# Optimization experiments

Measured on AMD Instinct MI355X. Metric: run time of the kernel, lower is better.

Reference implementation:

```python
import math
import jax
import jax.numpy as jnp
from jax import lax

D_MODEL = 2048
BATCH = 4
SEQ = 4096
DEPTH = 2

GRID_W = 64
CTX_LEN = 256
BRANCH_W = D_MODEL // 2
N_BRANCH = 3
MLA_NOPE = 128
MLA_ROPE = 64
MLA_V = 128
MLA_HEADS = BRANCH_W // MLA_V
MLA_Q_LORA = 512
MLA_KV_LORA = 512
ROPE_THETA = 10000.0
Q_BLOCK = 128
RWKV_HEAD = 64
RWKV_HEADS = BRANCH_W // RWKV_HEAD
RWKV_W = BRANCH_W
RWKV_DECAY_LORA = 64
RWKV_A_LORA = 64
RWKV_GATE_LORA = 160
RWKV_CONV = 3
RWKV_GN_EPS = 64e-5
L2_EPS = 1e-12
S5_WIDTH = BRANCH_W
S5_GROUP = 16
S5_GROUPS = S5_WIDTH // S5_GROUP
S5_STATE = 64
S5_DT_MIN = 1e-3
S5_DT_MAX = 1e-1
D_FF = 4 * D_MODEL
NORM_EPS = 1e-6
IN_SPLITS = (MLA_Q_LORA, MLA_KV_LORA, MLA_ROPE,
             RWKV_W, RWKV_W, RWKV_W,
             RWKV_DECAY_LORA, RWKV_DECAY_LORA, RWKV_A_LORA, RWKV_A_LORA, RWKV_GATE_LORA,
             S5_WIDTH, N_BRANCH * D_MODEL)
N_IN = sum(IN_SPLITS)


def rms_norm(x, g, eps=NORM_EPS):
    xf = x.astype(jnp.float32)
    y = xf * lax.rsqrt(jnp.mean(xf * xf, axis=-1, keepdims=True) + eps)
    return (y * g.astype(jnp.float32)).astype(x.dtype)


def modulate(h, shift, scale):
    return h * (1.0 + scale) + shift


def split_cols(z):
    out, start = [], 0
    for n in IN_SPLITS:
        out.append(z[..., start:start + n])
        start += n
    return out


def axial_rope_tables(rows, dtype):
    row = jnp.repeat(jnp.arange(rows, dtype=jnp.float32), GRID_W)
    col = jnp.tile(jnp.arange(GRID_W, dtype=jnp.float32), rows)
    n_freq = MLA_ROPE // 4
    inv = ROPE_THETA ** (-jnp.arange(n_freq, dtype=jnp.float32) / n_freq)
    ang = jnp.concatenate([row[:, None] * inv, col[:, None] * inv], axis=-1)
    return jnp.cos(ang).astype(dtype), jnp.sin(ang).astype(dtype)


def apply_rope(x, cos, sin):
    cos = cos[None, :, None, :]
    sin = sin[None, :, None, :]
    x1, x2 = jnp.split(x, 2, axis=-1)
    return jnp.concatenate([x1 * cos - x2 * sin, x1 * sin + x2 * cos], axis=-1)


def mla_queries(cq, q_lora_g, w_uq, qn_nope_g, qn_rope_g, rope):
    b, t, _ = cq.shape
    q = (rms_norm(cq, q_lora_g) @ w_uq).reshape(b, t, MLA_HEADS, MLA_NOPE + MLA_ROPE)
    q_nope = rms_norm(q[..., :MLA_NOPE], qn_nope_g)
    q_rope = rms_norm(q[..., MLA_NOPE:], qn_rope_g)
    if rope is not None:
        q_rope = apply_rope(q_rope, rope[0], rope[1])
    return jnp.concatenate([q_nope, q_rope], axis=-1)


def mla_keys_values(ckv, kr, kv_lora_g, w_ukv, kn_nope_g, kn_rope_g, rope):
    b, t, _ = ckv.shape
    kv = (rms_norm(ckv, kv_lora_g) @ w_ukv).reshape(b, t, MLA_HEADS, MLA_NOPE + MLA_V)
    k_nope = rms_norm(kv[..., :MLA_NOPE], kn_nope_g)
    k_rope = rms_norm(kr, kn_rope_g)[:, :, None, :]
    if rope is not None:
        k_rope = apply_rope(k_rope, rope[0], rope[1])
    k = jnp.concatenate([k_nope, jnp.broadcast_to(k_rope, (b, t, MLA_HEADS, MLA_ROPE))], axis=-1)
    return k, kv[..., MLA_NOPE:]


def softmax_attend(q, k, v):
    s = jnp.einsum('bqhd,bkhd->bhqk', q, k).astype(jnp.float32) * (1.0 / math.sqrt(q.shape[-1]))
    p = jax.nn.softmax(s, axis=-1).astype(v.dtype)
    return jnp.einsum('bhqk,bkhd->bqhd', p, v)


def blocked_attend(q, k, v):
    b, t, h, d = q.shape
    nb = t // Q_BLOCK
    qb = q.reshape(b, nb, Q_BLOCK, h, d).transpose(1, 0, 2, 3, 4)
    o = lax.map(lambda qi: softmax_attend(qi, k, v), qb)
    return o.transpose(1, 0, 2, 3, 4).reshape(b, t, h * v.shape[-1])


def centred_dwconv(x, w):
    return lax.conv_general_dilated(x, w[:, None, :].astype(x.dtype), window_strides=(1,), padding='SAME',
                                    dimension_numbers=('NWC', 'WIO', 'NWC'), feature_group_count=x.shape[-1])


def rwkv7_scan(r, decay, k, v, kk, a, s0, reverse, readout):
    f32 = jnp.float32
    xs = [jnp.swapaxes(z, 0, 1).astype(f32) for z in (r, decay, k, v, kk, a)]

    def step(S, inp):
        r_t, w_t, k_t, v_t, kk_t, a_t = inp
        sa = jnp.einsum('bhij,bhj->bhi', S, -kk_t)
        S = (S * w_t[:, :, None, :] + sa[..., None] * (kk_t * a_t)[:, :, None, :]
             + v_t[..., None] * k_t[:, :, None, :])
        y = jnp.einsum('bhij,bhj->bhi', S, r_t) if readout else None
        return S, y

    s, ys = lax.scan(step, s0, xs, reverse=reverse)
    return (jnp.swapaxes(ys, 0, 1) if readout else None), s


def rwkv_branch(r, k, v, wd, ad, gd, conv_w, w0, w2, a0, a2, g2, k_k, k_a, r_k, ln_g, ln_b, s0, readout):
    b, t, _ = r.shape
    heads = lambda z: z.reshape(b, t, RWKV_HEADS, RWKV_HEAD)
    r, k, v = jnp.split(centred_dwconv(jnp.concatenate([r, k, v], axis=-1), conv_w), 3, axis=-1)
    kk = heads(k * k_k).astype(jnp.float32)
    kk = kk * lax.rsqrt(jnp.sum(kk * kk, axis=-1, keepdims=True) + L2_EPS)
    ys, states, k_reps = [], [], []
    for d in range(2):
        w_log = -jax.nn.softplus(-(w0[d] + jnp.tanh(wd[d]) @ w2[d])) - 0.5
        decay = jnp.exp(-jnp.exp(w_log))
        a = jax.nn.sigmoid(a0[d] + ad[d] @ a2[d])
        k_rep = heads(k * (1.0 + (a - 1.0) * k_a))
        y, s = rwkv7_scan(heads(r), heads(decay), k_rep, heads(v), kk, heads(a), s0[d], d == 1, readout)
        ys.append(y)
        states.append(s)
        k_reps.append(k_rep)
    if not readout:
        return None, states
    y = ys[0] + ys[1]
    mu = jnp.mean(y, axis=-1, keepdims=True)
    var = jnp.mean(jnp.square(y - mu), axis=-1, keepdims=True)
    yn = ((y - mu) * lax.rsqrt(var + RWKV_GN_EPS)).reshape(b, t, RWKV_W) * ln_g + ln_b
    k_bonus = 0.5 * (k_reps[0] + k_reps[1])
    bonus = (jnp.sum(heads(r) * k_bonus * r_k, axis=-1, keepdims=True) * heads(v)).reshape(b, t, RWKV_W)
    out = (yn + bonus) * (jax.nn.sigmoid(gd) @ g2)
    return out.astype(r.dtype), states


def s5_discretise(lam_re, lam_im, log_dt, b_re, b_im):
    f32 = jnp.float32
    lam_re, lam_im, b_re, b_im = (z.astype(f32) for z in (lam_re, lam_im, b_re, b_im))
    dt = jnp.exp(log_dt.astype(f32))[:, None]
    mag = jnp.exp(lam_re * dt)
    a_re = mag * jnp.cos(lam_im * dt)
    a_im = mag * jnp.sin(lam_im * dt)
    den = lam_re * lam_re + lam_im * lam_im
    q_re = ((a_re - 1.0) * lam_re + a_im * lam_im) / den
    q_im = (a_im * lam_re - (a_re - 1.0) * lam_im) / den
    bb_re = q_re[..., None] * b_re - q_im[..., None] * b_im
    bb_im = q_re[..., None] * b_im + q_im[..., None] * b_re
    return a_re, a_im, bb_re, bb_im


def complex_linear_combine(e1, e2):
    a1r, a1i, b1r, b1i = e1
    a2r, a2i, b2r, b2i = e2
    return (a2r * a1r - a2i * a1i, a2r * a1i + a2i * a1r,
            a2r * b1r - a2i * b1i + b2r, a2r * b1i + a2i * b1r + b2i)


def s5_states(u, a_re, a_im, bb_re, bb_im, h0, reverse):
    bu_re = jnp.einsum('gpi,tbgi->tbgp', bb_re, u)
    bu_im = jnp.einsum('gpi,tbgi->tbgp', bb_im, u)
    if h0 is not None:
        h0_re, h0_im = h0
        first = -1 if reverse else 0
        bu_re = bu_re.at[first].add(a_re * h0_re - a_im * h0_im)
        bu_im = bu_im.at[first].add(a_re * h0_im + a_im * h0_re)
    t = u.shape[0]
    a_re_t = jnp.broadcast_to(a_re, (t, 1) + a_re.shape)
    a_im_t = jnp.broadcast_to(a_im, (t, 1) + a_im.shape)
    _, _, h_re, h_im = lax.associative_scan(complex_linear_combine, (a_re_t, a_im_t, bu_re, bu_im),
                                            reverse=reverse, axis=0)
    return h_re, h_im


def s5_branch(u, lam_re, lam_im, log_dt, b_re, b_im, c_re, c_im, d_skip, glu_w, glu_b, h0, readout):
    b, t, _ = u.shape
    f32 = jnp.float32
    ut = jnp.swapaxes(u, 0, 1).astype(f32).reshape(t, b, S5_GROUPS, S5_GROUP)
    ys, finals = [], []
    for d in range(2):
        rev = d == 1
        a_re, a_im, bb_re, bb_im = s5_discretise(lam_re[d], lam_im[d], log_dt[d], b_re[d], b_im[d])
        h_re, h_im = s5_states(ut, a_re, a_im, bb_re, bb_im, None if h0 is None else h0[d], rev)
        fin = 0 if rev else -1
        finals.append((h_re[fin], h_im[fin]))
        if readout:
            ys.append(jnp.einsum('gip,tbgp->tbgi', c_re[d].astype(f32), h_re)
                      - jnp.einsum('gip,tbgp->tbgi', c_im[d].astype(f32), h_im))
    if not readout:
        return None, finals
    y = jnp.swapaxes(ys[0] + ys[1], 0, 1).reshape(b, t, S5_WIDTH) + d_skip * u.astype(f32)
    z = jax.nn.gelu(y)
    out = z * jax.nn.sigmoid(z @ glu_w.astype(f32) + glu_b)
    return out.astype(u.dtype), finals


def gated_merge(gate_logits, branches, w_branch, w_out):
    b, t, _ = gate_logits.shape
    gates = jax.nn.sigmoid(gate_logits).reshape(b, t, N_BRANCH, D_MODEL)
    proj = jnp.einsum('btnc,ncd->btnd', jnp.stack(branches, axis=2), w_branch)
    return jnp.einsum('btnd,btnd->btd', gates, proj) @ w_out


def sq_relu_mlp(h, w1, w2):
    return jnp.square(jax.nn.relu(h @ w1)) @ w2


def setup_inputs(seed: int = 0) -> dict:
    key = jax.random.key(seed)
    ks = iter(jax.random.split(key, 48))
    f32 = jnp.float32
    L, D = DEPTH, D_MODEL

    def nrm(shape, scale):
        return scale * jax.random.normal(next(ks), shape, f32)

    def gain(shape):
        return 1.0 + nrm(shape, 0.02)

    n_frac = jnp.arange(RWKV_W, dtype=f32) / (RWKV_W - 1)
# ... rest of the reference not shown
```

## Files before the change

### kernel.hip

```cpp
#include <hip/hip_runtime.h>
#include <hip/hip_cooperative_groups.h>
#include <stdint.h>
#include <cstdio>
namespace cg = cooperative_groups;

#ifndef MULTI_LAUNCH
#define MULTI_LAUNCH 0
#endif

typedef unsigned short bf16;
using bf16x8 = __attribute__((ext_vector_type(8))) short;
using f32x4 = __attribute__((ext_vector_type(4))) float;
using f32x16 = __attribute__((ext_vector_type(16))) float;

#define DEV __device__ __forceinline__
constexpr int NT = 512, NW = 8;

constexpr int DM = 2048, ML = 16384, MC = 1024, MT = 17408, NIN = 11744, DFF = 8192, NKEY = 4352;
constexpr int C_CQ = 0, C_CKV = 512, C_KR = 1024, C_R = 1088, C_WD = 4160, C_AD = 4288, C_GD = 4416, C_U = 4576, C_GATE = 5600;

constexpr size_t OW_IN = 0;
constexpr size_t OW_UQ = OW_IN + (size_t)NIN * 2048;
constexpr size_t OW_UKV = OW_UQ + 1536 * 512;
constexpr size_t OW_W2 = OW_UKV + 2048 * 512;
constexpr size_t OW_A2 = OW_W2 + 2 * 1024 * 64;
constexpr size_t OW_G2 = OW_A2 + 2 * 1024 * 64;
constexpr size_t OW_GLU = OW_G2 + 1024 * 192;
constexpr size_t OW_BR = OW_GLU + 1024 * 1024;
constexpr size_t OW_OUT = OW_BR + (size_t)3 * 2048 * 1024;
constexpr size_t OW_M1 = OW_OUT + (size_t)2048 * 2048;
constexpr size_t OW_M2 = OW_M1 + (size_t)8192 * 2048;
constexpr size_t OW_END = OW_M2 + (size_t)8192 * 2048;

constexpr size_t SZ1K = (size_t)MT * 1024 * 2;
constexpr size_t B_WB = 0;
constexpr size_t B_HB = B_WB + OW_END * 2;
constexpr size_t B_ZB = B_HB + (size_t)MT * 2048 * 2;
constexpr size_t B_QB = B_ZB + (size_t)MT * NIN * 2;
constexpr size_t B_KN = B_QB + (size_t)MT * 1536 * 2;
constexpr size_t B_VT = B_KN + SZ1K;
constexpr size_t B_KR = B_VT + SZ1K;
constexpr size_t B_AF = B_KR + (size_t)MT * 64 * 2;
constexpr size_t B_AB = B_AF + SZ1K;
constexpr size_t B_GB = B_AB + SZ1K;
constexpr size_t B_SY = B_GB + SZ1K;
constexpr size_t B_XC = B_SY + SZ1K;
constexpr size_t B_MOD = B_XC + (size_t)MC * 2048 * 4;
constexpr size_t B_CNT = B_MOD + (size_t)2 * 5 * 12288 * 4;
constexpr size_t B_FLG = B_CNT + 256;
constexpr size_t B_END = B_FLG + 4096;

struct Params {
  const float* in[42];
  float* out;
  char* ws;
};

typedef __attribute__((ext_vector_type(2))) __bf16 hbf2;
DEV bf16 f2bf(float f) {
  __bf16 h = (__bf16)f;
  return *(unsigned short*)&h;
}
DEV float bf2f(bf16 h) { return __uint_as_float(((uint32_t)h) << 16); }
DEV uint32_t pack2(float a, float b) {
  hbf2 v;
  v[0] = (__bf16)a;
  v[1] = (__bf16)b;
  return *(uint32_t*)&v;
}
DEV float wsum(float v) {
#pragma unroll
  for (int o = 32; o > 0; o >>= 1) v += __shfl_xor(v, o);
  return v;
}
DEV float dpp_xor1(float v) {
  int i = __float_as_int(v);
  return __int_as_float(__builtin_amdgcn_update_dpp(0, i, 0xB1, 0xF, 0xF, true));
}
DEV float dpp_xor2(float v) {
  int i = __float_as_int(v);
  return __int_as_float(__builtin_amdgcn_update_dpp(0, i, 0x4E, 0xF, 0xF, true));
}
DEV float dpp_rmirror(float v) {
  int i = __float_as_int(v);
  return __int_as_float(__builtin_amdgcn_update_dpp(0, i, 0x140, 0xF, 0xF, true));
}
DEV float dpp_hmirror0(float v) {
  int i = __float_as_int(v);
  return __int_as_float(__builtin_amdgcn_update_dpp(0, i, 0x141, 0xF, 0xF, true));
}
DEV float wsum_fast(float v) {
  v += dpp_xor1(v);
  v += dpp_xor2(v);
  v += dpp_hmirror0(v);
  v += dpp_rmirror(v);
  v += __shfl_xor(v, 16);
  v += __shfl_xor(v, 32);
  return v;
}
DEV float sigmoidf_(float x) { return __builtin_amdgcn_rcpf(1.f + __expf(-x)); }

DEV void phase_mod(int tidv, int bidv, const Params& p, char* smem) {
  float* s_in = (float*)smem;
  float* red = s_in + 5 * 2048;
  float* mod = (float*)(p.ws + B_MOD);
  for (int i = tidv; i < 5 * 2048; i += NT) {
    int r = i >> 11, k = i & 2047;
    float v = r < 4 ? p.in[1][r * 2048 + k] : p.in[3][k];
    s_in[i] = v / (1.f + expf(-v));
  }
  __syncthreads();
  int kg = tidv >> 6, c = tidv & 63;
  for (int task = bidv; task < 2 * 192; task += gridDim.x) {
    int l = task / 192, n = (task % 192) * 64 + c;
    const float* w = p.in[4] + (size_t)l * 2048 * 12288 + n;
    float a0 = 0, a1 = 0, a2 = 0, a3 = 0, a4 = 0;
    int kb = kg * 256;
#pragma unroll 8
    for (int k = 0; k < 256; k++) {
      float wv = w[(size_t)(kb + k) * 12288];
      a0 += s_in[kb + k] * wv;
      a1 += s_in[2048 + kb + k] * wv;
      a2 += s_in[4096 + kb + k] * wv;
      a3 += s_in[6144 + kb + k] * wv;
      a4 += s_in[8192 + kb + k] * wv;
    }
    red[(kg * 5 + 0) * 64 + c] = a0;
    red[(kg * 5 + 1) * 64 + c] = a1;
    red[(kg * 5 + 2) * 64 + c] = a2;
    red[(kg * 5 + 3) * 64 + c] = a3;
    red[(kg * 5 + 4) * 64 + c] = a4;
    __syncthreads();
    if (kg == 0) {
      float bias = p.in[5][l * 12288 + n];
#pragma unroll
      for (int r = 0; r < 5; r++) {
        float v = 0.f;
#pragma unroll
        for (int g = 0; g < 8; g++) v += red[(g * 5 + r) * 64 + c];
        mod[(size_t)(l * 5 + r) * 12288 + n] = v + bias;
      }
    }
    __syncthreads();
  }
}

DEV void convT(int tidv, int bidv, const float* __restrict__ src, bf16* __restrict__ dst, int K, int N, const float* __restrict__ gain, char* smem, int dK = 0) {
  if (dK == 0) dK = K;
  float* t = (float*)smem;
  const int tk = (K + 63) >> 6, tn = (N + 63) >> 6, ntile = tk * tn;
  const int kk = tidv >> 4, n4 = (tidv & 15) * 4;
  float4 c0 = {0.f, 0.f, 0.f, 0.f}, c1 = {0.f, 0.f, 0.f, 0.f};
#define CV_LOAD(TILE)                                                                      \
  {                                                                                        \
    const int k0_ = ((TILE) / tn) * 64, n0_ = ((TILE) % tn) * 64;                          \
    c0 = float4{0.f, 0.f, 0.f, 0.f}; c1 = c0;                                              \
    if (n0_ + n4 < N) {                                                                    \
      if (k0_ + kk < K) { c0 = *(const float4*)(src + (size_t)(k0_ + kk) * N + n0_ + n4);  \
        if (gain) { float g = gain[k0_ + kk]; c0.x *= g; c0.y *= g; c0.z *= g; c0.w *= g; } }          \
      if (k0_ + kk + 32 < K) { c1 = *(const float4*)(src + (size_t)(k0_ + kk + 32) * N + n0_ + n4);    \
        if (gain) { float g = gain[k0_ + kk + 32]; c1.x *= g; c1.y *= g; c1.z *= g; c1.w *= g; } }     \
    }                                                                                      \
  }
  if (bidv < ntile) CV_LOAD(bidv)
  for (int tile = bidv; tile < ntile; tile += gridDim.x) {
    int k0 = (tile / tn) * 64, n0 = (tile % tn) * 64;
    __syncthreads();
    t[kk * 65 + n4 + 0] = c0.x; t[kk * 65 + n4 + 1] = c0.y; t[kk * 65 + n4 + 2] = c0.z; t[kk * 65 + n4 + 3] = c0.w;
    t[(kk + 32) * 65 + n4 + 0] = c1.x; t[(kk + 32) * 65 + n4 + 1] = c1.y; t[(kk + 32) * 65 + n4 + 2] = c1.z; t[(kk + 32) * 65 + n4 + 3] = c1.w;
    __syncthreads();
    if (tile + (int)gridDim.x < ntile) CV_LOAD(tile + (int)gridDim.x)
    {
      int c = tidv;
      int nn = c >> 3, kc = c & 7;
      if (n0 + nn < N && k0 + kc * 8 < dK) {
        uint4 o;
        o.x = pack2(t[(kc * 8 + 0) * 65 + nn], t[(kc * 8 + 1) * 65 + nn]);
        o.y = pack2(t[(kc * 8 + 2) * 65 + nn], t[(kc * 8 + 3) * 65 + nn]);
        o.z = pack2(t[(kc * 8 + 4) * 65 + nn], t[(kc * 8 + 5) * 65 + nn]);
        o.w = pack2(t[(kc * 8 + 6) * 65 + nn], t[(kc * 8 + 7) * 65 + nn]);
        *(uint4*)(dst + (size_t)(n0 + nn) * dK + k0 + kc * 8) = o;
      }
    }
  }
#undef CV_LOAD
}

DEV void phase_convw(int tidv, int bidv, const Params& p, int l, char* smem) {
  bf16* wb = (bf16*)(p.ws + B_WB);
  convT(tidv, bidv, p.in[8] + (size_t)l * 2048 * NIN, wb + OW_IN, 2048, NIN, nullptr, smem);
  convT(tidv, bidv, p.in[40] + (size_t)l * 2048 * 8192, wb + OW_M1, 2048, 8192, nullptr, smem);
  convT(tidv, bidv, p.in[41] + (size_t)l * 8192 * 2048, wb + OW_M2, 8192, 2048, nullptr, smem);
  for (int n = 0; n < 3; n++)
    convT(tidv, bidv, p.in[38] + (size_t)(l * 3 + n) * 1024 * 2048, wb + OW_BR + (size_t)n * 2048 * 1024, 1024, 2048, nullptr, smem);
  convT(tidv, bidv, p.in[39] + (size_t)l * 2048 * 2048, wb + OW_OUT, 2048, 2048, nullptr, smem);
  convT(tidv, bidv, p.in[11] + (size_t)l * 512 * 1536, wb + OW_UQ, 512, 1536, p.in[9] + l * 512, smem);
  convT(tidv, bidv, p.in[12] + (size_t)l * 512 * 2048, wb + OW_UKV, 512, 2048, p.in[10] + l * 512, smem);
  convT(tidv, bidv, p.in[36] + (size_t)l * 1024 * 1024, wb + OW_GLU, 1024, 1024, nullptr, smem);
  for (int d = 0; d < 2; d++) {
    convT(tidv, bidv, p.in[19] + (size_t)(l * 2 + d) * 64 * 1024, wb + OW_W2 + (size_t)d * 65536, 64, 1024, nullptr, smem);
    convT(tidv, bidv, p.in[21] + (size_t)(l * 2 + d) * 64 * 1024, wb + OW_A2 + (size_t)d * 65536, 64, 1024, nullptr, smem);
  }
  convT(tidv, bidv, p.in[22] + (size_t)l * 160 * 1024, wb + OW_G2, 160, 1024, nullptr, smem, 192);
}

DEV void phase_norm(int tidv, int bidv, const float* xlat, const float* xctx, const float* g, const float* mod, int shOff, int scOff, bf16* H, int nrows) {
  int wave = tidv >> 6, lane = tidv & 63;
  for (int row = bidv * NW + wave; row < nrows; row += gridDim.x * NW) {
    const float* x = row < ML ? xlat + (size_t)row * 2048 : xctx + (size_t)(row - ML) * 2048;
    int b = row < ML ? (row >> 12) : 4;
    const float* sh = mod + b * 12288 + shOff;
    const float* sc = mod + b * 12288 + scOff;
    float4 v[8];
    float ss = 0.f;
#pragma unroll
    for (int i = 0; i < 8; i++) {
      v[i] = *(const float4*)(x + i * 256 + lane * 4);
      ss += v[i].x * v[i].x + v[i].y * v[i].y + v[i].z * v[i].z + v[i].w * v[i].w;
    }
    ss = wsum_fast(ss);
    float rinv = rsqrtf(ss * (1.f / 2048.f) + 1e-6f);
#pragma unroll
    for (int i = 0; i < 8; i++) {
      int c = i * 256 + lane * 4;
      float4 g4 = *(const float4*)(g + c), s4 = *(const float4*)(sc + c), h4 = *(const float4*)(sh + c);
      float y0 = v[i].x * rinv * g4.x * (1.f + s4.x) + h4.x;
      float y1 = v[i].y * rinv * g4.y * (1.f + s4.y) + h4.y;
      float y2 = v[i].z * rinv * g4.z * (1.f + s4.z) + h4.z;
      float y3 = v[i].w * rinv * g4.w * (1.f + s4.w) + h4.w;
      uint2 o;
      o.x = pack2(y0, y1);
      o.y = pack2(y2, y3);
      *(uint2*)(H + (size_t)row * 2048 + c) = o;
    }
  }
}

constexpr int LDT = 72;
constexpr int GA_BYTES = 256 * LDT * 2;
constexpr int GSTAGE = 512 * LDT * 2;
constexpr int SM_RINV = 2 * GSTAGE;
constexpr int SM_ITEM = SM_RINV + 1024;
constexpr int LDS_BYTES = SM_ITEM + 16;
DEV float sumsq8(uint4 r) {
  float s = 0.f, x;
  x = bf2f((bf16)(r.x & 0xffff)); s += x * x; x = bf2f((bf16)(r.x >> 16)); s += x * x;
  x = bf2f((bf16)(r.y & 0xffff)); s += x * x; x = bf2f((bf16)(r.y >> 16)); s += x * x;
  x = bf2f((bf16)(r.z & 0xffff)); s += x * x; x = bf2f((bf16)(r.z >> 16)); s += x * x;
  x = bf2f((bf16)(r.w & 0xffff)); s += x * x; x = bf2f((bf16)(r.w >> 16)); s += x * x;
  return s;
}

template <bool ROWNORM>
DEV void gemm_mainloop(int tidv, int bidv, const bf16* __restrict__ A, int lda, bool amap, const bf16* __restrict__ Bt, int K, int N, int m0, int n0,
                       char* smem, f32x16 (&acc)[4][2]) {
  float* srinv = (float*)(smem + SM_RINV);
  const int tid = tidv, lane = tid & 63, wave = tid >> 6;
  const int wm = wave >> 2, wn = wave & 3;
  const int lr = tid >> 3, kc = tid & 7;
  const char* abase = (const char*)(A + (size_t)m0 * lda);
  const char* bbase = (const char*)(Bt + (size_t)n0 * K);
  const uint32_t voa = (uint32_t)(lr * lda + kc * 8) * 2u;
  const uint32_t astep = (uint32_t)(64 * lda) * 2u;
  const uint32_t vob0 = (uint32_t)(lr * K + kc * 8) * 2u;
  const uint32_t bstep = (uint32_t)(64 * K) * 2u;
  const uint32_t lds_st = (uint32_t)(lr * LDT + kc * 8) * 2u;
  const int nk = K >> 6;
  uint4 xa0, xa1, xa2, xa3, xb0, xb1, xb2, xb3;
#define G_LOAD(KT)                                                         \
  {                                                                        \
    const int k0_ = (KT) << 6;                                             \
    const int ka_ = amap ? ((k0_ >> 7) * 192 + (k0_ & 127)) : k0_;         \
    xa0 = *(const uint4*)(abase + (size_t)ka_ * 2 + voa);                  \
    xa1 = *(const uint4*)(abase + (size_t)ka_ * 2 + astep + voa);          \
    xa2 = *(const uint4*)(abase + (size_t)ka_ * 2 + 2 * astep + voa);      \
    xa3 = *(const uint4*)(abase + (size_t)ka_ * 2 + 3 * astep + voa);      \
    xb0 = *(const uint4*)(bbase + (size_t)k0_ * 2 + vob0);                 \
    xb1 = *(const uint4*)(bbase + (size_t)k0_ * 2 + bstep + vob0);         \
    xb2 = *(const uint4*)(bbase + (size_t)k0_ * 2 + 2 * bstep + vob0);     \
    xb3 = *(const uint4*)(bbase + (size_t)k0_ * 2 + 3 * bstep + vob0);     \
  }
#define G_STORE(SN)                                                  \
  *(uint4*)((SN) + lds_st) = xa0;                                    \
  *(uint4*)((SN) + 1 * (64 * LDT * 2) + lds_st) = xa1;               \
  *(uint4*)((SN) + 2 * (64 * LDT * 2) + lds_st) = xa2;               \
  *(uint4*)((SN) + 3 * (64 * LDT * 2) + lds_st) = xa3;               \
  *(uint4*)((SN) + GA_BYTES + lds_st) = xb0;                         \
  *(uint4*)((SN) + GA_BYTES + 1 * (64 * LDT * 2) + lds_st) = xb1;    \
  *(uint4*)((SN) + GA_BYTES + 2 * (64 * LDT * 2) + lds_st) = xb2;    \
  *(uint4*)((SN) + GA_BYTES + 3 * (64 * LDT * 2) + lds_st) = xb3;
  const uint32_t fa = (uint32_t)((wm * 128 + (lane & 31)) * LDT + (lane >> 5) * 8) * 2u;
  const uint32_t fb = (uint32_t)GA_BYTES + (uint32_t)((wn * 64 + (lane & 31)) * LDT + (lane >> 5) * 8) * 2u;
  const int nkm = nk - 1;
  if (ROWNORM) {
    __syncthreads();
#pragma unroll 1
    for (int i = 0; i < 4; i++) {
      float ss = 0.f;
      for (int kk = 0; kk < nk; kk++) ss += sumsq8(*(const uint4*)(abase + (size_t)kk * 128 + i * astep + voa));
      ss += __shfl_xor(ss, 1); ss += __shfl_xor(ss, 2); ss += __shfl_xor(ss, 4);
      if (kc == 0) srinv[lr + 64 * i] = rsqrtf(ss / (float)K + 1e-6f);
    }
  }
  G_LOAD(0)
  __syncthreads();
  G_STORE(smem)
  G_LOAD((1 < nkm ? 1 : nkm))
  __syncthreads();
#define G_FRAG(P, ST, KS)                                                            \
  P##a0 = *(const bf16x8*)((ST) + fa + 0 * (32 * LDT * 2) + (KS) * 32);                \
  P##a1 = *(const bf16x8*)((ST) + fa + 1 * (32 * LDT * 2) + (KS) * 32);                \
  P##a2 = *(const bf16x8*)((ST) + fa + 2 * (32 * LDT * 2) + (KS) * 32);                \
  P##a3 = *(const bf16x8*)((ST) + fa + 3 * (32 * LDT * 2) + (KS) * 32);                \
  P##b0 = *(const bf16x8*)((ST) + fb + 0 * (32 * LDT * 2) + (KS) * 32);                \
  P##b1 = *(const bf16x8*)((ST) + fb + 1 * (32 * LDT * 2) + (KS) * 32);
#define G_MMA(P)                                                                              \
  acc[0][0] = __builtin_amdgcn_mfma_f32_32x32x16_bf16(P##b0, P##a0, acc[0][0], 0, 0, 0);      \
  acc[0][1] = __builtin_amdgcn_mfma_f32_32x32x16_bf16(P##b1, P##a0, acc[0][1], 0, 0, 0);      \
  acc[1][0] = __builtin_amdgcn_mfma_f32_32x32x16_bf16(P##b0, P##a1, acc[1][0], 0, 0, 0);      \
  acc[1][1] = __builtin_amdgcn_mfma_f32_32x32x16_bf16(P##b1, P##a1, acc[1][1], 0, 0, 0);      \
  acc[2][0] = __builtin_amdgcn_mfma_f32_32x32x16_bf16(P##b0, P##a2, acc[2][0], 0, 0, 0);      \
  acc[2][1] = __builtin_amdgcn_mfma_f32_32x32x16_bf16(P##b1, P##a2, acc[2][1], 0, 0, 0);      \
  acc[3][0] = __builtin_amdgcn_mfma_f32_32x32x16_bf16(P##b0, P##a3, acc[3][0], 0, 0, 0);      \
  acc[3][1] = __builtin_amdgcn_mfma_f32_32x32x16_bf16(P##b1, P##a3, acc[3][1], 0, 0, 0);
  bf16x8 pa0, pa1, pa2, pa3, pb0, pb1, qa0, qa1, qa2, qa3, qb0, qb1;
#pragma unroll 1
  for (int kt = 0; kt < nk; kt++) {
    const char* st = smem + (kt & 1) * GSTAGE;
    char* sn = smem + ((kt + 1) & 1) * GSTAGE;
    if (!ROWNORM) {
      G_FRAG(p, st, 0)
      G_FRAG(q, st, 1)
      __builtin_amdgcn_sched_barrier(0);
      G_MMA(p)
      __builtin_amdgcn_sched_barrier(0);
      G_FRAG(p, st, 2)
      __builtin_amdgcn_sched_barrier(0);
      G_MMA(q)
      __builtin_amdgcn_sched_barrier(0);
      G_FRAG(q, st, 3)
      if (kt + 1 < nk) { G_STORE(sn) }
      G_LOAD((kt + 2 < nkm ? kt + 2 : nkm))
      __builtin_amdgcn_sched_barrier(0);
      G_MMA(p)
      __builtin_amdgcn_sched_barrier(0);
      G_MMA(q)
    } else {
      G_FRAG(p, st, 0)
      __builtin_amdgcn_sched_barrier(0);
      G_MMA(p)
      __builtin_amdgcn_sched_barrier(0);
      G_FRAG(p, st, 1)
      __builtin_amdgcn_sched_barrier(0);
      G_MMA(p)
      __builtin_amdgcn_sched_barrier(0);
      G_FRAG(p, st, 2)
// ... 564 lines not shown
#pragma unroll
    for (int e = 1; e < 16; e++) tmax = fmaxf(tmax, sacc[0][e]);
#pragma unroll
    for (int e = 0; e < 16; e++) tmax = fmaxf(tmax, sacc[1][e]);
    tmax = fmaxf(tmax, __shfl_xor(tmax, 32));
    float mnew = fmaxf(mrun, tmax);
    float alpha = __builtin_amdgcn_exp2f(mrun - mnew);
    mrun = mnew;
    float psum = 0.f;
#pragma unroll
    for (int m = 0; m < 2; m++)
#pragma unroll
      for (int e = 0; e < 16; e++) { float pv = __builtin_amdgcn_exp2f(sacc[m][e] - mnew); sacc[m][e] = pv; psum += pv; }
    lrun = lrun * alpha + psum;
    if (__any(alpha != 1.f)) {
#pragma unroll
      for (int i = 0; i < 4; i++)
#pragma unroll
        for (int e = 0; e < 16; e++) oacc[i][e] *= alpha;
    }
#pragma unroll
    for (int s = 0; s < 4; s++) {
      const int m = s >> 1, s2 = s & 1;
      bf16x8 pf;
#pragma unroll
      for (int j = 0; j < 8; j++) pf[j] = (short)f2bf(sacc[m][8 * s2 + j]);
#pragma unroll
      for (int i = 0; i < 4; i++) {
        bf16x8 vf = *(const bf16x8*)(sV + (i * 32 + r) * 72 + m * 32 + s2 * 16 + hf * 8);
        oacc[i] = __builtin_amdgcn_mfma_f32_32x32x16_bf16(vf, pf, oacc[i], 0, 0, 0);
      }
      __builtin_amdgcn_sched_barrier(0);
    }
  }
#undef ATT_LOAD
  lrun += __shfl_xor(lrun, 32);
  const float inv = 1.f / lrun;
  bf16* op = QB + (size_t)(qrow0 + wave * 32 + r) * 1536 + hd * 192;
  if (dry) op = (bf16*)(ws + B_END) + ((((size_t)(qrow0 + wave * 32 + r) * 1536 + hd * 192)) & 0x3ffff8);
#pragma unroll
  for (int i = 0; i < 4; i++)
#pragma unroll
    for (int g = 0; g < 4; g++) {
      uint2 o;
      o.x = pack2(oacc[i][4 * g] * inv, oacc[i][4 * g + 1] * inv);
      o.y = pack2(oacc[i][4 * g + 2] * inv, oacc[i][4 * g + 3] * inv);
      *(uint2*)(op + 32 * i + 8 * g + 4 * hf) = o;
    }
}

DEV void phase_mixers(int tidv, int bidv, const Params& p, int l, char* smem, int dry) {
  int* s_item = (int*)(smem + SM_ITEM);
#ifdef PROBE_PARTS
  const int parts = dry ? PROBE_PARTS : 7;
#else
  const int parts = 7;
#endif
  for (int task = bidv; task < 192; task += gridDim.x) {
    if (task < 128 && !(parts & 1)) continue;
    if (task >= 128 && !(parts & 2)) continue;
    if (task < 128) rwkv_scan(tidv, bidv, p, l, task, smem, dry);
    else s5_scan(tidv, bidv, p, l, (task - 128) * 8 + (tidv >> 6), smem + (tidv >> 6) * 9472, dry);
  }
  const int nlat = 512, ntot = (parts & 4) ? ((l == 0) ? 544 : 512) : 0;
  int* cnt = (int*)(p.ws + B_CNT) + l + 2 * dry;
#if !defined(MIX_ONLY) || MIX_ONLY == 2
  while (true) {
    __syncthreads();
    if (tidv == 0) *s_item = atomicAdd(cnt, 1);
    __syncthreads();
    int item = *s_item;
    if (item >= ntot) break;
    if (item < nlat) attn_item(tidv, bidv, p, item, false, smem, dry);
    else attn_item(tidv, bidv, p, item - nlat, true, smem, dry);
  }
#endif
}

DEV float gelu_tanh(float x) {
  float u = 0.7978845608028654f * (x + 0.044715f * x * x * x);
  return 0.5f * x * (1.f + tanhf(u));
}

DEV void phase_post(int tidv, int bidv, const Params& p, int l, int M) {
  char* ws = p.ws;
  const bf16* Z = (const bf16*)(ws + B_ZB);
  const int wave = tidv >> 6, lane = tidv & 63;
  const float* cw = p.in[17] + (size_t)l * 3 * 3072;
  const bf16* YF = (const bf16*)(ws + B_HB);
  const bf16* YB = (const bf16*)(ws + B_HB + SZ1K);
  const bf16* AF = (const bf16*)(ws + B_AF);
  const bf16* AB = (const bf16*)(ws + B_AB);
  bf16* GB = (bf16*)(ws + B_GB);
  {
    const int gw = bidv * NW + wave, nwv = gridDim.x * NW;
    const int h = gw & 15, ch = h * 64 + lane;
    const float c_r0 = cw[ch], c_r1 = cw[3072 + ch], c_r2 = cw[6144 + ch];
    const float c_k0 = cw[1024 + ch], c_k1 = cw[3072 + 1024 + ch], c_k2 = cw[6144 + 1024 + ch];
    const float c_v0 = cw[2048 + ch], c_v1 = cw[3072 + 2048 + ch], c_v2 = cw[6144 + 2048 + ch];
    const float lng = p.in[26][l * 1024 + ch], lnb = p.in[27][l * 1024 + ch];
    const float kac = p.in[24][l * 1024 + ch], rkc = p.in[25][l * 1024 + ch];
    for (int row = gw >> 4; row < M; row += (nwv >> 4)) {
      int tau, len;
      if (row < ML) { tau = row & 4095; len = 4096; } else { tau = (row - ML) & 255; len = 256; }
      size_t o = (size_t)row * 1024 + ch;
      float y = bf2f(YF[o]) + bf2f(YB[o]);
      const bf16* z = Z + (size_t)row * NIN + C_R + ch;
      float r1 = bf2f(z[0]), k1 = bf2f(z[1024]), v1 = bf2f(z[2048]);
      float r0 = 0.f, k0 = 0.f, v0 = 0.f, r2 = 0.f, k2 = 0.f, v2 = 0.f;
      if (tau > 0) { const bf16* zm = z - NIN; r0 = bf2f(zm[0]); k0 = bf2f(zm[1024]); v0 = bf2f(zm[2048]); }
      if (tau < len - 1) { const bf16* zp = z + NIN; r2 = bf2f(zp[0]); k2 = bf2f(zp[1024]); v2 = bf2f(zp[2048]); }
      float am = 0.5f * (bf2f(AF[o]) + bf2f(AB[o]));
      float gate = bf2f(GB[o]);
      float mu = wsum_fast(y) * (1.f / 64.f);
      float dv = y - mu;
      float var = wsum_fast(dv * dv) * (1.f / 64.f);
      float yn = dv * rsqrtf(var + 64e-5f) * lng + lnb;
      float rr = c_r0 * r0 + c_r1 * r1 + c_r2 * r2;
      float kk = c_k0 * k0 + c_k1 * k1 + c_k2 * k2;
      float vv = c_v0 * v0 + c_v1 * v1 + c_v2 * v2;
      float kbon = kk * (1.f + (am - 1.f) * kac);
      float s = wsum_fast(rr * kbon * rkc);
      GB[o] = f2bf((yn + s * vv) * gate);
    }
  }
  bf16* SY = (bf16*)(ws + B_SY);
  const float* dsk = p.in[35] + l * 1024;
  const int n4 = M * 256;
  for (int i = bidv * NT + tidv; i < n4; i += gridDim.x * NT) {
    int row = i >> 8, c = (i & 255) * 4;
    uint2 a = *(const uint2*)(SY + (size_t)row * 1024 + c);
    uint2 bq = *(const uint2*)(Z + (size_t)row * NIN + c);
    uint2 u = *(const uint2*)(Z + (size_t)row * NIN + C_U + c);
    float4 dd = *(const float4*)(dsk + c);
    float y0 = bf2f((bf16)(a.x & 0xffff)) + bf2f((bf16)(bq.x & 0xffff)) + dd.x * bf2f((bf16)(u.x & 0xffff));
    float y1 = bf2f((bf16)(a.x >> 16)) + bf2f((bf16)(bq.x >> 16)) + dd.y * bf2f((bf16)(u.x >> 16));
    float y2 = bf2f((bf16)(a.y & 0xffff)) + bf2f((bf16)(bq.y & 0xffff)) + dd.z * bf2f((bf16)(u.y & 0xffff));
    float y3 = bf2f((bf16)(a.y >> 16)) + bf2f((bf16)(bq.y >> 16)) + dd.w * bf2f((bf16)(u.y >> 16));
    uint2 o;
    o.x = pack2(gelu_tanh(y0), gelu_tanh(y1));
    o.y = pack2(gelu_tanh(y2), gelu_tanh(y3));
    *(uint2*)(SY + (size_t)row * 1024 + c) = o;
  }
}

constexpr int NPH = 25;

DEV void run_phase(int tidv, int bidv, const Params& p, int ph, char* smem, int dry) {
  char* ws = p.ws;
#ifndef ONLY_S
  if (ph == 0) {
    if (bidv == 0 && tidv < 4) ((int*)(ws + B_CNT))[tidv] = 0;
    phase_mod(tidv, bidv, p, smem);
    phase_convw(tidv, bidv, p, 0, smem);
    return;
  }
#endif
  const int l = (ph - 1) / 12, s = (ph - 1) % 12;
#ifdef ONLY_S
  if (s != ONLY_S) return;
#endif
  const bf16* wb = (const bf16*)(ws + B_WB);
  const float* mod = (const float*)(ws + B_MOD) + (size_t)l * 5 * 12288;
  float* XC = (float*)(ws + B_XC);
  const float* xin_lat = l == 0 ? p.in[0] : p.out;
  const float* xin_ctx = l == 0 ? p.in[2] : XC;
  bf16* HB = (bf16*)(ws + B_HB);
  bf16* Z = (bf16*)(ws + B_ZB);
  bf16* H2 = (bf16*)(ws + B_KN);
  const int Mpost = l == 0 ? MT : ML;
  switch (s) {
    case 0:
      if (l == 1) phase_convw(tidv, bidv, p, 1, smem);
      phase_norm(tidv, bidv, xin_lat, xin_ctx, p.in[6] + l * 2048, mod, 0, 2048, HB, MT);
      break;
    case 1:
      run_gemm<G_IN>(tidv, bidv, p, l, smem, HB, 2048, wb + OW_IN, 2048, NIN, MT, 0, nullptr, nullptr, nullptr, nullptr);
      break;
    case 2:
#if !defined(PH2_ONLY) || PH2_ONLY == 0
      run_gemm<G_UKV>(tidv, bidv, p, l, smem, Z + C_CKV, NIN, wb + OW_UKV, 512, 2048, MT, 0, nullptr, nullptr, nullptr, nullptr);
#endif
#if !defined(PH2_ONLY) || PH2_ONLY == 1
      run_gemm<G_UQ>(tidv, bidv, p, l, smem, Z + C_CQ, NIN, wb + OW_UQ, 512, 1536, MT, 0, nullptr, nullptr, nullptr, nullptr, 224);
#endif
#if !defined(PH2_ONLY) || PH2_ONLY == 2
      run_gemm<G_G2>(tidv, bidv, p, l, smem, Z + C_GD, NIN, wb + OW_G2, 192, 1024, MT, 0, nullptr, nullptr, nullptr, nullptr, 72);
#endif
#if !defined(PH2_ONLY) || PH2_ONLY == 3
      for (int d = 0; d < 2; d++) {
        run_gemm<G_W2>(tidv, bidv, p, l, smem, Z + C_WD + 64 * d, NIN, wb + OW_W2 + (size_t)d * 65536, 64, 1024, MT, d, nullptr, nullptr, nullptr, nullptr, 56 - 32 * d);
        run_gemm<G_A2>(tidv, bidv, p, l, smem, Z + C_AD + 64 * d, NIN, wb + OW_A2 + (size_t)d * 65536, 64, 1024, MT, d, nullptr, nullptr, nullptr, nullptr, 40 - 32 * d);
      }
#endif
      break;
    case 3: phase_mla_post(tidv, bidv, p, l); break;
    case 4: phase_mixers(tidv, bidv, p, l, smem, dry); break;
    case 5: phase_post(tidv, bidv, p, l, Mpost); break;
    case 6:
      run_gemm<G_GLU>(tidv, bidv, p, l, smem, (const bf16*)(ws + B_SY), 1024, wb + OW_GLU, 1024, 1024, Mpost, 0, nullptr, nullptr, nullptr, nullptr);
      break;
    case 7:
      run_gemm<G_MG0>(tidv, bidv, p, l, smem, (const bf16*)(ws + B_QB), 1536, wb + OW_BR, 1024, 2048, Mpost, 0, nullptr, nullptr, nullptr, nullptr);
      run_gemm<G_MG1>(tidv, bidv, p, l, smem, (const bf16*)(ws + B_GB), 1024, wb + OW_BR + (size_t)2048 * 1024, 1024, 2048, Mpost, 0, nullptr, nullptr, nullptr, nullptr);
      run_gemm<G_MG2>(tidv, bidv, p, l, smem, Z, NIN, wb + OW_BR + (size_t)2 * 2048 * 1024, 1024, 2048, Mpost, 0, nullptr, nullptr, nullptr, nullptr);
      break;
    case 8:
      run_gemm<G_OUT>(tidv, bidv, p, l, smem, HB, 2048, wb + OW_OUT, 2048, 2048, Mpost, 0, xin_lat, xin_ctx, p.out, XC);
      break;
    case 9:
      phase_norm(tidv, bidv, p.out, XC, p.in[7] + l * 2048, mod, 6144, 8192, H2, Mpost);
      break;
    case 10:
      run_gemm<G_M1>(tidv, bidv, p, l, smem, H2, 2048, wb + OW_M1, 2048, 8192, Mpost, 0, nullptr, nullptr, nullptr, nullptr);
      break;
    case 11:
      run_gemm<G_M2>(tidv, bidv, p, l, smem, Z, 8192, wb + OW_M2, 8192, 2048, Mpost, 0, nullptr, nullptr, p.out, XC);
      break;
  }
}

DEV void grid_barrier(unsigned* cnt, unsigned target) {
  asm volatile("s_waitcnt vmcnt(0)" ::: "memory");
  __syncthreads();
  if (threadIdx.x == 0) {
    __builtin_amdgcn_fence(__ATOMIC_RELEASE, "agent");
    asm volatile("s_waitcnt vmcnt(0)" ::: "memory");
    __hip_atomic_fetch_add(cnt, 1u, __ATOMIC_RELAXED, __HIP_MEMORY_SCOPE_AGENT);
    unsigned spins = 0;
    while (__hip_atomic_load(cnt, __ATOMIC_RELAXED, __HIP_MEMORY_SCOPE_AGENT) < target) {
      __builtin_amdgcn_s_sleep(1);
      if (++spins > (1u << 21)) break;
    }
    __builtin_amdgcn_fence(__ATOMIC_ACQUIRE, "agent");
    asm volatile("s_waitcnt vmcnt(0)" ::: "memory");
  }
  __syncthreads();
}

__global__ void __launch_bounds__(NT) fwd_megakernel(Params p, int ph0, int ph1, int dryflag) {
  extern __shared__ __attribute__((aligned(16))) char smem[];
  for (int ph = ph0; ph < ph1; ph++) {
    int tidv = threadIdx.x, bidv = blockIdx.x;
    asm volatile("" : "+v"(tidv));
    asm volatile("" : "+s"(bidv));
#ifdef PROBE_MASK
    if (dryflag && ((ph == 0 && (PROBE_MASK & 0x1000)) || (ph > 0 && ((PROBE_MASK >> ((ph - 1) % 12)) & 1)))) {
      run_phase(tidv, bidv, p, ph, smem, dryflag);
      cg::this_grid().sync();
    }
#endif
    run_phase(tidv, bidv, p, ph, smem, 0);
    if (ph + 1 < ph1) {
      if (ph == ph0) cg::this_grid().sync();
      else grid_barrier((unsigned*)(p.ws + B_FLG), (unsigned)(ph - ph0) * gridDim.x);
    }
  }
}

extern "C" void kernel_launch(void* const* d_in, const int* in_sizes, int n_in, void* d_out, int out_size, void* d_ws, size_t ws_size,
                              hipStream_t stream) {
  static int grid_blocks = 0;
  if (!grid_blocks) {
    int dev = 0, cus = 0, per_cu = 0;
    (void)hipGetDevice(&dev);
    (void)hipDeviceGetAttribute(&cus, hipDeviceAttributeMultiprocessorCount, dev);
    if (hipFuncSetAttribute((const void*)fwd_megakernel, hipFuncAttributeMaxDynamicSharedMemorySize, LDS_BYTES) != hipSuccess) {
      fprintf(stderr, "hipFuncSetAttribute(%d B dynamic LDS) failed\n", LDS_BYTES);
      return;
    }
    if (hipOccupancyMaxActiveBlocksPerMultiprocessor(&per_cu, (const void*)fwd_megakernel, NT, LDS_BYTES) != hipSuccess || per_cu < 1) {
      fprintf(stderr, "occupancy query failed / kernel not resident\n");
      return;
    }
    grid_blocks = cus;
  }
  Params p{};
  for (int i = 0; i < 42; i++) p.in[i] = (const float*)d_in[i];
  p.out = (float*)d_out;
  p.ws = (char*)d_ws;
  if (ws_size < B_END + (8u << 20)) { fprintf(stderr, "workspace too small\n"); return; }
  int ph0 = 0, ph1 = NPH;
  int dryflag = 1;
  void* args[] = {&p, &ph0, &ph1, &dryflag};
  (void)hipMemsetAsync((char*)d_ws + B_FLG, 0, 4096, stream);
  hipError_t e = hipLaunchCooperativeKernel((void*)fwd_megakernel, dim3(grid_blocks), dim3(NT), args, LDS_BYTES, stream);
  if (e != hipSuccess) fprintf(stderr, "cooperative launch failed: %s (grid %d)\n", hipGetErrorString(e), grid_blocks);
}
```

Baseline: 10.71 ms.

## Overlap layer-1 weight conversion with idle blocks in layer-0 MLP-down GEMM

Weight conversion for layer 1 is split. Everything except the MLP-down weight now runs on the blocks left idle after the tail wave of the layer-0 final GEMM phase. Only the MLP-down weight conversion stays in layer 1's first phase. The goal is to hide conversion work behind the GEMM's partial last wave instead of serialising it before the norm. This depends on the idle-block estimate matching the GEMM's actual tile distribution. The layer-1 weight buffers must also not be read during layer 0's final phase, since they are overwritten while it runs.

```diff
diff --git a/kernel.hip b/kernel.hip
--- a/kernel.hip
+++ b/kernel.hip
@@ -145,7 +145,7 @@
   }
 }
 
-DEV void convT(int tidv, int bidv, const float* __restrict__ src, bf16* __restrict__ dst, int K, int N, const float* __restrict__ gain, char* smem, int dK = 0) {
+DEV void convT(int tidv, int bidv, const float* __restrict__ src, bf16* __restrict__ dst, int K, int N, const float* __restrict__ gain, char* smem, int dK, int vb, int nvb) {
   if (dK == 0) dK = K;
   float* t = (float*)smem;
   const int tk = (K + 63) >> 6, tn = (N + 63) >> 6, ntile = tk * tn;
@@ -162,14 +162,14 @@
         if (gain) { float g = gain[k0_ + kk + 32]; c1.x *= g; c1.y *= g; c1.z *= g; c1.w *= g; } }     \
     }                                                                                      \
   }
-  if (bidv < ntile) CV_LOAD(bidv)
-  for (int tile = bidv; tile < ntile; tile += gridDim.x) {
+  if (vb < ntile) CV_LOAD(vb)
+  for (int tile = vb; tile < ntile; tile += nvb) {
     int k0 = (tile / tn) * 64, n0 = (tile % tn) * 64;
     __syncthreads();
     t[kk * 65 + n4 + 0] = c0.x; t[kk * 65 + n4 + 1] = c0.y; t[kk * 65 + n4 + 2] = c0.z; t[kk * 65 + n4 + 3] = c0.w;
     t[(kk + 32) * 65 + n4 + 0] = c1.x; t[(kk + 32) * 65 + n4 + 1] = c1.y; t[(kk + 32) * 65 + n4 + 2] = c1.z; t[(kk + 32) * 65 + n4 + 3] = c1.w;
     __syncthreads();
-    if (tile + (int)gridDim.x < ntile) CV_LOAD(tile + (int)gridDim.x)
+    if (tile + nvb < ntile) CV_LOAD(tile + nvb)
     {
       int c = tidv;
       int nn = c >> 3, kc = c & 7;
@@ -186,22 +186,23 @@
 #undef CV_LOAD
 }
 
-DEV void phase_convw(int tidv, int bidv, const Params& p, int l, char* smem) {
+DEV void phase_convw(int tidv, int bidv, const Params& p, int l, char* smem, int which, int vb, int nvb) {
   bf16* wb = (bf16*)(p.ws + B_WB);
-  convT(tidv, bidv, p.in[8] + (size_t)l * 2048 * NIN, wb + OW_IN, 2048, NIN, nullptr, smem);
-  convT(tidv, bidv, p.in[40] + (size_t)l * 2048 * 8192, wb + OW_M1, 2048, 8192, nullptr, smem);
-  convT(tidv, bidv, p.in[41] + (size_t)l * 8192 * 2048, wb + OW_M2, 8192, 2048, nullptr, smem);
+  if (which & 2) convT(tidv, bidv, p.in[41] + (size_t)l * 8192 * 2048, wb + OW_M2, 8192, 2048, nullptr, smem, 0, vb, nvb);
+  if (!(which & 1)) return;
+  convT(tidv, bidv, p.in[8] + (size_t)l * 2048 * NIN, wb + OW_IN, 2048, NIN, nullptr, smem, 0, vb, nvb);
+  convT(tidv, bidv, p.in[40] + (size_t)l * 2048 * 8192, wb + OW_M1, 2048, 8192, nullptr, smem, 0, vb, nvb);
   for (int n = 0; n < 3; n++)
-    convT(tidv, bidv, p.in[38] + (size_t)(l * 3 + n) * 1024 * 2048, wb + OW_BR + (size_t)n * 2048 * 1024, 1024, 2048, nullptr, smem);
-  convT(tidv, bidv, p.in[39] + (size_t)l * 2048 * 2048, wb + OW_OUT, 2048, 2048, nullptr, smem);
-  convT(tidv, bidv, p.in[11] + (size_t)l * 512 * 1536, wb + OW_UQ, 512, 1536, p.in[9] + l * 512, smem);
-  convT(tidv, bidv, p.in[12] + (size_t)l * 512 * 2048, wb + OW_UKV, 512, 2048, p.in[10] + l * 512, smem);
-  convT(tidv, bidv, p.in[36] + (size_t)l * 1024 * 1024, wb + OW_GLU, 1024, 1024, nullptr, smem);
+    convT(tidv, bidv, p.in[38] + (size_t)(l * 3 + n) * 1024 * 2048, wb + OW_BR + (size_t)n * 2048 * 1024, 1024, 2048, nullptr, smem, 0, vb, nvb);
+  convT(tidv, bidv, p.in[39] + (size_t)l * 2048 * 2048, wb + OW_OUT, 2048, 2048, nullptr, smem, 0, vb, nvb);
+  convT(tidv, bidv, p.in[11] + (size_t)l * 512 * 1536, wb + OW_UQ, 512, 1536, p.in[9] + l * 512, smem, 0, vb, nvb);
+  convT(tidv, bidv, p.in[12] + (size_t)l * 512 * 2048, wb + OW_UKV, 512, 2048, p.in[10] + l * 512, smem, 0, vb, nvb);
+  convT(tidv, bidv, p.in[36] + (size_t)l * 1024 * 1024, wb + OW_GLU, 1024, 1024, nullptr, smem, 0, vb, nvb);
   for (int d = 0; d < 2; d++) {
-    convT(tidv, bidv, p.in[19] + (size_t)(l * 2 + d) * 64 * 1024, wb + OW_W2 + (size_t)d * 65536, 64, 1024, nullptr, smem);
-    convT(tidv, bidv, p.in[21] + (size_t)(l * 2 + d) * 64 * 1024, wb + OW_A2 + (size_t)d * 65536, 64, 1024, nullptr, smem);
-  }
-  convT(tidv, bidv, p.in[22] + (size_t)l * 160 * 1024, wb + OW_G2, 160, 1024, nullptr, smem, 192);
+    convT(tidv, bidv, p.in[19] + (size_t)(l * 2 + d) * 64 * 1024, wb + OW_W2 + (size_t)d * 65536, 64, 1024, nullptr, smem, 0, vb, nvb);
+    convT(tidv, bidv, p.in[21] + (size_t)(l * 2 + d) * 64 * 1024, wb + OW_A2 + (size_t)d * 65536, 64, 1024, nullptr, smem, 0, vb, nvb);
+  }
+  convT(tidv, bidv, p.in[22] + (size_t)l * 160 * 1024, wb + OW_G2, 160, 1024, nullptr, smem, 192, vb, nvb);
 }
 
 DEV void phase_norm(int tidv, int bidv, const float* xlat, const float* xctx, const float* g, const float* mod, int shOff, int scOff, bf16* H, int nrows) {
@@ -1072,7 +1073,7 @@
   if (ph == 0) {
     if (bidv == 0 && tidv < 4) ((int*)(ws + B_CNT))[tidv] = 0;
     phase_mod(tidv, bidv, p, smem);
-    phase_convw(tidv, bidv, p, 0, smem);
+    phase_convw(tidv, bidv, p, 0, smem, 3, bidv, (int)gridDim.x);
     return;
   }
 #endif
@@ -1091,7 +1092,7 @@
   const int Mpost = l == 0 ? MT : ML;
   switch (s) {
     case 0:
-      if (l == 1) phase_convw(tidv, bidv, p, 1, smem);
+      if (l == 1) phase_convw(tidv, bidv, p, 1, smem, 2, bidv, (int)gridDim.x);
       phase_norm(tidv, bidv, xin_lat, xin_ctx, p.in[6] + l * 2048, mod, 0, 2048, HB, MT);
       break;
     case 1:
@@ -1136,6 +1137,10 @@
       break;
     case 11:
       run_gemm<G_M2>(tidv, bidv, p, l, smem, Z, 8192, wb + OW_M2, 8192, 2048, Mpost, 0, nullptr, nullptr, p.out, XC);
+      if (l == 0) {
+        const int ex = ((Mpost >> 8) * 8) % (int)gridDim.x;
+        if (bidv >= ex) phase_convw(tidv, bidv, p, 1, smem, 1, bidv - ex, (int)gridDim.x - ex);
+      }
       break;
   }
 }
```

Result: no change. 10.67 ms (-0.3%).
